# Optimization experiments

Hardware: AMD Instinct MI355X
Metric: run time of the kernel (lower is better)

Reference implementation:

```python
"""Hybrid diffusion / flow-matching backbone: DEPTH layers of a trunk with parallel head groups.

Each layer: adaLN-modulated sandwich RMSNorm around (a) a token-mixing sub-layer whose mixing width
is split between a multi-scale pooling mixer (PoolFormer style, 4 channel groups, windows 2/4/8/16,
centred, cumulative-sum form) and 2-D neighbourhood attention over the latent grid (NATTEN style,
min(8,ROWS) x 16 clamped window, learned 2-D relative position bias, plus all context keys in the same
softmax), concatenated into one output projection; and (b) a squared-ReLU MLP. Context tokens are an
un-noised prefix sharing all layer weights, modulated by c_ctx, and read only context tokens.

Inputs: x (BATCH, SEQ, D_MODEL), c (BATCH, D_MODEL), ctx (BATCH, CTX_LEN, D_MODEL), c_ctx (D_MODEL,),
plus per-layer parameters stacked on a leading DEPTH axis. Output: latent stream (BATCH, SEQ, D_MODEL).
"""
import jax, jax.numpy as jnp
from jax import lax
import numpy as np

D_MODEL = 1024
BATCH = 8
SEQ = 4096
DEPTH = 4

GRID_W = 64
CTX_LEN = 256
MIX_WIDTH = D_MODEL
POOL_WIDTH = MIX_WIDTH // 2
N_POOL_GROUPS = 4
POOL_GROUP_DIM = POOL_WIDTH // N_POOL_GROUPS
POOL_WINDOWS = (2, 4, 8, 16)
ATTN_WIDTH = MIX_WIDTH - POOL_WIDTH
N_HEADS = 8
HEAD_DIM = ATTN_WIDTH // N_HEADS
NA_KH = 8
NA_KW = 16
NA_QB = 16
NA_KB = 32
NA_NCB = GRID_W // NA_QB
D_FF = 4 * D_MODEL
N_MOD = 6
EPS = 1e-6


def _rmsnorm(x, g):
    x32 = x.astype(jnp.float32)
    y = x32 * lax.rsqrt(jnp.mean(x32 * x32, axis=-1, keepdims=True) + EPS)
    return (y * g.astype(jnp.float32)).astype(x.dtype)


def _modulate(x, gain, shift, scale):
    return _rmsnorm(x, gain) * (1 + scale) + shift


def _project(h, w_in_l):
    p = h @ w_in_l
    B, L, _ = p.shape
    u = p[..., :POOL_WIDTH]
    q, k, v = jnp.split(p[..., POOL_WIDTH:], 3, axis=-1)
    shp = (B, L, N_HEADS, HEAD_DIM)
    return u, q.reshape(shp), k.reshape(shp), v.reshape(shp)


def _pool_mixer(u, pool_w, pool_scale):
    B, L, _ = u.shape
    u32 = u.reshape(B, L, N_POOL_GROUPS, POOL_GROUP_DIM).astype(jnp.float32)
    cs = jnp.concatenate([jnp.zeros_like(u32[:, :1]), jnp.cumsum(u32, axis=1)], axis=1)
    t = jnp.arange(L)
    diffs = []
    for g, w in enumerate(POOL_WINDOWS):
        lo = w // 2
        hi = w - 1 - lo
        start = jnp.clip(t - lo, 0, L)
        end = jnp.clip(t + hi + 1, 0, L)
        count = (end - start).astype(jnp.float32)[None, :, None]
        diffs.append((cs[:, end, g] - cs[:, start, g]) / count - u32[:, :, g])
    d = jnp.stack(diffs, axis=2).astype(u.dtype)
    y = jnp.einsum('blgc,gcd->blgd', d, pool_w)
    return y.reshape(B, L, POOL_WIDTH) * pool_scale


def _na_column_tables():
    qcol = np.arange(GRID_W).reshape(NA_NCB, NA_QB)
    q_start = np.clip(qcol - NA_KW // 2, 0, GRID_W - NA_KW)
    kc0 = np.clip(np.arange(NA_NCB) * NA_QB - NA_KW // 2, 0, GRID_W - NA_KB)
    col_idx = kc0[:, None] + np.arange(NA_KB)
    kc = col_idx[:, None, :]
    mask = (kc >= q_start[:, :, None]) & (kc < q_start[:, :, None] + NA_KW)
    dc = np.clip(kc - qcol[:, :, None] + NA_KW - 1, 0, 2 * NA_KW - 2)
    return col_idx.astype(np.int32), mask, dc.astype(np.int32)


def _neighbourhood_attention(q, k, v, k_ctx, v_ctx, rpb):
    B, L, H, Dh = q.shape
    rows = L // GRID_W
    kh = min(NA_KH, rows)
    col_np, mask_np, dc_np = _na_column_tables()
    col_idx = jnp.asarray(col_np)
    col_mask = jnp.asarray(mask_np)[:, :, None, :]
    dc_idx = jnp.asarray(dc_np)[:, :, None, :]
    qg = q.reshape(B, rows, GRID_W, H, Dh)
    kg = k.reshape(B, rows, GRID_W, H, Dh)
    vg = v.reshape(B, rows, GRID_W, H, Dh)
    scale = Dh ** -0.5
    n_loc = kh * NA_KB

    def row_block(r):
        rs = jnp.clip(r - kh // 2, 0, rows - kh)
        q_r = lax.dynamic_index_in_dim(qg, r, axis=1, keepdims=False).reshape(B, NA_NCB, NA_QB, H, Dh)
        k_b = lax.dynamic_slice_in_dim(kg, rs, kh, axis=1)[:, :, col_idx]
        v_b = lax.dynamic_slice_in_dim(vg, rs, kh, axis=1)[:, :, col_idx]
        s_loc = jnp.einsum('bnqhd,brnkhd->bhnqrk', q_r, k_b).astype(jnp.float32) * scale
        dr_idx = rs + jnp.arange(kh) - r + (NA_KH - 1)
        bias = rpb[:, dr_idx[None, None, :, None], dc_idx]
        s_loc = jnp.where(col_mask, s_loc + bias.astype(jnp.float32), -jnp.inf)
        s_ctx = jnp.einsum('bnqhd,bkhd->bhnqk', q_r, k_ctx).astype(jnp.float32) * scale
        s = jnp.concatenate([s_loc.reshape(B, H, NA_NCB, NA_QB, n_loc), s_ctx], axis=-1)
        p = jax.nn.softmax(s, axis=-1).astype(v.dtype)
        p_loc = p[..., :n_loc].reshape(B, H, NA_NCB, NA_QB, kh, NA_KB)
        p_ctx = p[..., n_loc:]
        o = (jnp.einsum('bhnqrk,brnkhd->bnqhd', p_loc, v_b)
             + jnp.einsum('bhnqk,bkhd->bnqhd', p_ctx, v_ctx))
        return o.reshape(B, GRID_W, H, Dh)

    out = lax.map(row_block, jnp.arange(rows))
    return jnp.moveaxis(out, 0, 1).reshape(B, L, H * Dh)


def _context_attention(q, k, v):
    B, C, H, Dh = q.shape
    s = jnp.einsum('bqhd,bkhd->bhqk', q, k).astype(jnp.float32) * (Dh ** -0.5)
    p = jax.nn.softmax(s, axis=-1).astype(v.dtype)
    return jnp.einsum('bhqk,bkhd->bqhd', p, v).reshape(B, C, H * Dh)


def _sq_relu_mlp(h, w1, w2):
    return jnp.square(jax.nn.relu(h @ w1)) @ w2


def setup_inputs(seed: int = 0) -> dict:
    key = jax.random.key(seed)
    ks = jax.random.split(key, 17)
    D = D_MODEL
    nrm = jax.random.normal
    return {
        'x': nrm(ks[0], (BATCH, SEQ, D), jnp.float32),
        'c': nrm(ks[1], (BATCH, D), jnp.float32),
        'ctx': nrm(ks[2], (BATCH, CTX_LEN, D), jnp.float32),
        'c_ctx': nrm(ks[3], (D,), jnp.float32),
        'w_mod': nrm(ks[4], (DEPTH, D, N_MOD * D), jnp.float32) * (0.5 * D ** -0.5),
        'b_mod': nrm(ks[5], (DEPTH, N_MOD * D), jnp.float32) * 0.02,
        'g_pre_mix': 1.0 + 0.1 * nrm(ks[6], (DEPTH, D), jnp.float32),
        'g_post_mix': 1.0 + 0.1 * nrm(ks[7], (DEPTH, D), jnp.float32),
        'g_pre_mlp': 1.0 + 0.1 * nrm(ks[8], (DEPTH, D), jnp.float32),
        'g_post_mlp': 1.0 + 0.1 * nrm(ks[9], (DEPTH, D), jnp.float32),
        'w_in': nrm(ks[10], (DEPTH, D, POOL_WIDTH + 3 * ATTN_WIDTH), jnp.float32) * D ** -0.5,
        'pool_w': nrm(ks[11], (DEPTH, N_POOL_GROUPS, POOL_GROUP_DIM, POOL_GROUP_DIM), jnp.float32) * POOL_GROUP_DIM ** -0.5,
        'pool_scale': 1.0 + 0.1 * nrm(ks[12], (DEPTH, POOL_WIDTH), jnp.float32),
        'rpb': 0.1 * nrm(ks[13], (DEPTH, N_HEADS, 2 * NA_KH - 1, 2 * NA_KW - 1), jnp.float32),
        'w_out': nrm(ks[14], (DEPTH, MIX_WIDTH, D), jnp.float32) * MIX_WIDTH ** -0.5,
        'w_mlp_in': nrm(ks[15], (DEPTH, D, D_FF), jnp.float32) * D ** -0.5,
        'w_mlp_out': nrm(ks[16], (DEPTH, D_FF, D), jnp.float32) * D_FF ** -0.5,
    }


def reference(x, c, ctx, c_ctx, w_mod, b_mod, g_pre_mix, g_post_mix, g_pre_mlp, g_post_mlp,
              w_in, pool_w, pool_scale, rpb, w_out, w_mlp_in, w_mlp_out):
    for l in range(DEPTH):
        last = l == DEPTH - 1
        mod_x = (jax.nn.silu(c) @ w_mod[l] + b_mod[l])[:, None, :]
        mod_c = jax.nn.silu(c_ctx) @ w_mod[l] + b_mod[l]
        sh1, sc1, gt1, sh2, sc2, gt2 = jnp.split(mod_x, N_MOD, axis=-1)
        csh1, csc1, cgt1, csh2, csc2, cgt2 = jnp.split(mod_c, N_MOD, axis=-1)

        h_x = _modulate(x, g_pre_mix[l], sh1, sc1)
        h_c = _modulate(ctx, g_pre_mix[l], csh1, csc1)
        u_x, q_x, k_x, v_x = _project(h_x, w_in[l])
        u_c, q_c, k_c, v_c = _project(h_c, w_in[l])
        attn_x = _neighbourhood_attention(q_x, k_x, v_x, k_c, v_c, rpb[l])
        mix_x = jnp.concatenate([_pool_mixer(u_x, pool_w[l], pool_scale[l]), attn_x], axis=-1) @ w_out[l]
        x = x + gt1 * _rmsnorm(mix_x, g_post_mix[l])
        y_x = _sq_relu_mlp(_modulate(x, g_pre_mlp[l], sh2, sc2), w_mlp_in[l], w_mlp_out[l])
        x = x + gt2 * _rmsnorm(y_x, g_post_mlp[l])

        if not last:
            attn_c = _context_attention(q_c, k_c, v_c)
            mix_c = jnp.concatenate([_pool_mixer(u_c, pool_w[l], pool_scale[l]), attn_c], axis=-1) @ w_out[l]
            ctx = ctx + cgt1 * _rmsnorm(mix_c, g_post_mix[l])
            y_c = _sq_relu_mlp(_modulate(ctx, g_pre_mlp[l], csh2, csc2), w_mlp_in[l], w_mlp_out[l])
            ctx = ctx + cgt2 * _rmsnorm(y_c, g_post_mlp[l])
    return x
```

## Files before the change

kernel.hip:

```cpp
#include <hip/hip_runtime.h>
#include <hip/hip_cooperative_groups.h>
#include <cstdio>
#include <cstdint>
namespace cg = cooperative_groups;

#ifndef MK_SPLIT
#define MK_SPLIT 0
#endif

#ifndef PROBE_DUP
#define PROBE_DUP 0
#endif
#define LAS __attribute__((address_space(3)))
typedef unsigned short bf16_t;
typedef short bf16x8 __attribute__((ext_vector_type(8)));
typedef float f32x4 __attribute__((ext_vector_type(4)));
typedef float f32x2 __attribute__((ext_vector_type(2)));
typedef unsigned u32x4 __attribute__((ext_vector_type(4)));
typedef unsigned u32x2 __attribute__((ext_vector_type(2)));

constexpr int DM = 1024, NB = 8, SEQ = 4096, CT = 256, DEPTH = 4, FF = 4096, NIN = 2048;
constexpr int ML = NB * SEQ, MC = NB * CT, MT = ML + MC;
constexpr int NMOD = 6 * DM;
constexpr int VTP = MT + 128;
// ... 197 lines not shown
__device__ __forceinline__ unsigned xb_xcc_id() { return (unsigned)__builtin_amdgcn_s_getreg((3 << 11) | 20) & 0xFu; }
#define XB_SPIN(cond, bar) do { unsigned _sp = 0; while (cond) { __builtin_amdgcn_s_sleep(1); \
    if ((++_sp & 255u) == 0u) { if (xb_ld(&(bar)[XB_TMO])) break; if (_sp > XB_SPIN_CAP) { atomicAdd(&(bar)[XB_TMO], 1u); break; } } } } while (0)
struct XcdBarrier { unsigned* bar; unsigned x; volatile LAS unsigned* st; };
__device__ __forceinline__ XcdBarrier xcd_barrier_post(unsigned* bar, volatile LAS unsigned* st) {
    XcdBarrier b; b.bar = bar; b.x = xb_xcc_id(); b.st = st;
    if (threadIdx.x == 0) (void)xb_add(&bar[XB_XCNT(b.x)], 1u);
    return b;
}
__device__ __forceinline__ void xcd_barrier_complete(unsigned* bar, unsigned x, unsigned& nloc, unsigned& nx) {
    const unsigned G = gridDim.x * gridDim.y * gridDim.z;
    unsigned sum, cnt, mine, sp = 0u;
    for (;;) {
        sum = 0u; cnt = 0u; mine = 0u;
#pragma unroll
        for (unsigned j = 0; j < 16; ++j) { const unsigned c = xb_ld(&bar[XB_XCNT(j)]); sum += c; cnt += (c > 0u) ? 1u : 0u; mine = (j == x) ? c : mine; }
        if (sum == G) break;
        __builtin_amdgcn_s_sleep(1);
        if ((++sp & 255u) == 0u) { if (xb_ld(&bar[XB_TMO])) break; if (sp > XB_SPIN_CAP) { atomicAdd(&bar[XB_TMO], 1u); break; } }
    }
    nloc = mine > 0u ? mine : 1u; nx = cnt > 0u ? cnt : 1u;
}
__device__ __forceinline__ void xcd_barrier(const XcdBarrier& b) {
    asm volatile("s_waitcnt vmcnt(0)" ::: "memory");
    __syncthreads();
    if (threadIdx.x == 0) {
        unsigned* bar = b.bar;
        __builtin_amdgcn_s_waitcnt(0);
        unsigned nloc = b.st[0], nx = b.st[1];
        if (nloc == 0u) { xcd_barrier_complete(bar, b.x, nloc, nx); b.st[0] = nloc; b.st[1] = nx; }
        const unsigned old = xb_add(&bar[XB_XSUB(b.x)], 1u);
        const unsigned gen = old / nloc;
        if (old + 1u == (gen + 1u) * nloc) {
            __builtin_amdgcn_fence(__ATOMIC_RELEASE, "agent");
            asm volatile("s_waitcnt vmcnt(0)" ::: "memory");
            const unsigned og = xb_add(&bar[XB_TOP], 1u);
            const unsigned tg = og / nx;
            if (og + 1u == (tg + 1u) * nx) xb_add(&bar[XB_TOPGEN], 1u);
            else XB_SPIN(xb_ld(&bar[XB_TOPGEN]) == tg, bar);
            __builtin_amdgcn_fence(__ATOMIC_ACQUIRE, "agent");
            xb_add(&bar[XB_XGEN(b.x)], 1u);
            asm volatile("s_waitcnt vmcnt(0)" ::: "memory");
        } else {
            XB_SPIN(xb_ld(&bar[XB_XGEN(b.x)]) == gen, bar);
            __builtin_amdgcn_fence(__ATOMIC_ACQUIRE, "agent");
            asm volatile("s_waitcnt vmcnt(0)" ::: "memory");
        }
    }
    __syncthreads();
}

struct Params {
    const float* in[17];
    float* out; unsigned char* ws;
    int ph_lo, ph_hi;
};
enum { I_X = 0, I_C, I_CTX, I_CCTX, I_WMOD, I_BMOD, I_GPREMIX, I_GPOSTMIX, I_GPREMLP, I_GPOSTMLP, I_WIN, I_POOLW, I_POOLS, I_RPB, I_WOUT, I_W1, I_W2 };

__device__ __forceinline__ void transpose_item(const float* W, int ldw, bf16_t* WT, int ldt, int kofs, int nblk, LAS float* scr, int item, int lane) {
    const int kb = item / nblk, nb = item % nblk, k0 = 64 * kb, n0 = 32 * nb;
#pragma unroll 8
    for (int i = 0; i < 32; ++i) { const int kk = 2 * i + (lane >> 5); scr[kk * 33 + (lane & 31)] = W[(size_t)(k0 + kk) * ldw + n0 + (lane & 31)]; }
    LDS_WAIT(); asm volatile("" ::: "memory");
    const int c = lane & 7;
#pragma unroll
    for (int j = 0; j < 4; ++j) { const int n = (lane >> 3) + 8 * j; const LAS float* s = scr + (8 * c) * 33 + n;
        u32x4 o; o.x = cvt_pk_bf16(s[0 * 33], s[1 * 33]); o.y = cvt_pk_bf16(s[2 * 33], s[3 * 33]); o.z = cvt_pk_bf16(s[4 * 33], s[5 * 33]); o.w = cvt_pk_bf16(s[6 * 33], s[7 * 33]);
        *(u32x4*)(WT + (size_t)(n0 + n) * ldt + kofs + k0 + 8 * c) = o; }
    LDS_WAIT(); asm volatile("" ::: "memory");
}

__device__ __forceinline__ float silu_f(float v) { return v / (1.f + __expf(-v)); }

__device__ __forceinline__ void mod_item(const Params& p, LAS unsigned char* lds, int item, int tid, int wave, int lane) {
    LAS float* sv = (LAS float*)lds;
    LAS float* part = (LAS float*)(lds + 36864);
    const int l = item / 24, j0 = (item % 24) * 256;
    for (int i = tid; i < 9 * 1024; i += NTHR) { const int r = i >> 10, k = i & 1023; const float v = (r < 8) ? p.in[I_C][r * 1024 + k] : p.in[I_CCTX][k]; sv[i] = silu_f(v); }
    __syncthreads();
    f32x4 acc[9];
#pragma unroll
    for (int r = 0; r < 9; ++r) acc[r] = (f32x4){0.f, 0.f, 0.f, 0.f};
    const float* wp = p.in[I_WMOD] + (size_t)l * DM * NMOD + (size_t)(wave * 128) * NMOD + j0 + 4 * lane;
#pragma unroll 1
    for (int k8 = 0; k8 < 128; k8 += 8) {
        f32x4 wv[8];
#pragma unroll
        for (int u = 0; u < 8; ++u) wv[u] = *(const f32x4*)(wp + (size_t)(k8 + u) * NMOD);
#pragma unroll
        for (int u = 0; u < 8; ++u)
#pragma unroll
            for (int r = 0; r < 9; ++r) { const float s = sv[r * 1024 + wave * 128 + k8 + u]; acc[r] += wv[u] * s; }
    }
#pragma unroll
    for (int r = 0; r < 9; ++r) *(LAS f32x4*)(part + (wave * 9 + r) * 256 + 4 * lane) = acc[r];
    __syncthreads();
    float* mod = (float*)(p.ws + WS_MOD) + (size_t)l * 9 * NMOD;
    for (int i = tid; i < 9 * 256; i += NTHR) { const int r = i >> 8, j = i & 255; float s = p.in[I_BMOD][l * NMOD + j0 + j];
#pragma unroll
        for (int w = 0; w < 8; ++w) s += part[(w * 9 + r) * 256 + j];
        mod[r * NMOD + j0 + j] = s; }
    __syncthreads();
}

__device__ __forceinline__ void weff_item(const Params& p, LAS unsigned char* lds, int item, int tid, int wave, int lane) {
    LAS float* pw = (LAS float*)lds;
    LAS float* wo = (LAS float*)(lds + 128 * 129 * 4);
    const int l = item >> 6, g = (item >> 4) & 3, n0 = (item & 15) * 64;
    const float* pwg = p.in[I_POOLW] + ((size_t)l * 4 + g) * 128 * 128;
    for (int i = tid; i < 128 * 128; i += NTHR) pw[(i >> 7) * 129 + (i & 127)] = pwg[i];
    const float* wog = p.in[I_WOUT] + (size_t)l * DM * DM + (size_t)(g * 128) * DM + n0;
    const float* psg = p.in[I_POOLS] + l * 512 + g * 128;
    for (int i = tid; i < 128 * 64; i += NTHR) { const int d = i >> 6, n = i & 63; wo[i] = wog[(size_t)d * DM + n] * psg[d]; }
    __syncthreads();
    float acc[16];
#pragma unroll
    for (int c = 0; c < 16; ++c) acc[c] = 0.f;
    const int n = lane, cb = wave * 16;
#pragma unroll 4
    for (int d = 0; d < 128; ++d) { const float w = wo[d * 64 + n];
#pragma unroll
        for (int c = 0; c < 16; ++c) acc[c] += pw[(cb + c) * 129 + d] * w; }
    bf16_t* dst = (bf16_t*)(p.ws + WS_WOUT) + (size_t)l * DM * DM + (size_t)(n0 + n) * DM + g * 128 + cb;
    u32x4 o0, o1;
    o0.x = cvt_pk_bf16(acc[0], acc[1]); o0.y = cvt_pk_bf16(acc[2], acc[3]); o0.z = cvt_pk_bf16(acc[4], acc[5]); o0.w = cvt_pk_bf16(acc[6], acc[7]);
    o1.x = cvt_pk_bf16(acc[8], acc[9]); o1.y = cvt_pk_bf16(acc[10], acc[11]); o1.z = cvt_pk_bf16(acc[12], acc[13]); o1.w = cvt_pk_bf16(acc[14], acc[15]);
    *(u32x4*)dst = o0; *(u32x4*)(dst + 8) = o1;
    __syncthreads();
}

__device__ __forceinline__ void phase_prologue(const Params& p, LAS unsigned char* lds, int G, int tid, int wave, int lane) {
    for (int it = blockIdx.x; it < DEPTH * 24; it += G) mod_item(p, lds, it, tid, wave, lane);
    for (int it = blockIdx.x; it < DEPTH * 64; it += G) weff_item(p, lds, it, tid, wave, lane);
    LAS float* scr = (LAS float*)(lds + wave * 16384);
    const int gw = blockIdx.x * NWAVES + wave, NGW = G * NWAVES;
    constexpr int I_IN = 16 * 64, I_O = 8 * 32, I_1 = 16 * 128, I_2 = 64 * 32, I_L = I_IN + I_O + I_1 + I_2;
    for (int it = gw; it < DEPTH * I_L; it += NGW) {
        const int l = it / I_L; int r = it % I_L;
        if (r < I_IN) { transpose_item(p.in[I_WIN] + (size_t)l * DM * NIN, NIN, (bf16_t*)(p.ws + WS_WIN) + (size_t)l * NIN * DM, DM, 0, NIN / 32, scr, r, lane); continue; } r -= I_IN;
        if (r < I_O) { transpose_item(p.in[I_WOUT] + (size_t)l * DM * DM + (size_t)512 * DM, DM, (bf16_t*)(p.ws + WS_WOUT) + (size_t)l * DM * DM, DM, 512, DM / 32, scr, r, lane); continue; } r -= I_O;
        if (r < I_1) { transpose_item(p.in[I_W1] + (size_t)l * DM * FF, FF, (bf16_t*)(p.ws + WS_W1) + (size_t)l * FF * DM, DM, 0, FF / 32, scr, r, lane); continue; } r -= I_1;
        transpose_item(p.in[I_W2] + (size_t)l * FF * DM, DM, (bf16_t*)(p.ws + WS_W2) + (size_t)l * DM * FF, FF, 0, DM / 32, scr, r, lane);
    }
}

struct RowArgs {
    const void* xlat; const void* xctx; bool xin_f32;
    void* olat; void* octx; bool xout_f32;
    const float* gpost; const float* mod_cur;
    int gate_off;
    const float* gpre; const float* mod_nxt; int sh_off, sc_off;
    int nrows; bool has_y, write_xn, ctx_split;
};
__device__ __forceinline__ void phase_rows(const Params& p, const RowArgs& a, int G, int wave, int lane) {
    bf16_t* XN = (bf16_t*)(p.ws + WS_XN);
    const int gw = blockIdx.x * NWAVES + wave, NGW = G * NWAVES;
    f32x4 gpo[4], gpr[4];
#pragma unroll
    for (int j = 0; j < 4; ++j) { const int c = 4 * lane + 256 * j;
        gpo[j] = a.has_y ? *(const f32x4*)(a.gpost + c) : (f32x4){0.f, 0.f, 0.f, 0.f};
        gpr[j] = a.write_xn ? *(const f32x4*)(a.gpre + c) : (f32x4){0.f, 0.f, 0.f, 0.f}; }
    const int nfull = (a.nrows / 2) / NGW, rest = a.nrows - 2 * nfull * NGW; const bool single = rest <= NGW;
    const int nit = nfull + (rest > 0 ? (single ? 1 : (rest / 2 + NGW - 1) / NGW) : 0);
#pragma unroll 1
    for (int it = 0; it < nit; ++it) {
        const bool tail = it >= nfull; const int mpr = gw + it * NGW;
        const int m0 = (tail && single) ? 2 * nfull * NGW + gw : 2 * mpr, d1 = (tail && single) ? 0 : DM;
        if (tail && (single ? gw >= rest : mpr >= a.nrows / 2)) break;
        const bool isl = m0 < ML; const int rb = isl ? (m0 >> 12) : 8;
        const size_t xoff = isl ? (size_t)m0 * DM : (size_t)(m0 - ML) * DM;
        const void* xrb = isl ? a.xlat : a.xctx; void* xob = isl ? a.olat : a.octx;
        bf16_t* xn = XN + (size_t)m0 * DM;
        const size_t moff = (size_t)rb * NMOD;
        f32x4 v[2][4], y[2][4], gt[4], sh[4], sc[4];
        if (a.xin_f32) {
#pragma unroll
            for (int u = 0; u < 2; ++u)
#pragma unroll
                for (int j = 0; j < 4; ++j) v[u][j] = *(const f32x4*)((const float*)xrb + xoff + u * d1 + 4 * lane + 256 * j);
        } else {
#pragma unroll
            for (int u = 0; u < 2; ++u)
#pragma unroll
                for (int j = 0; j < 4; ++j) { const u32x2 xw = *(const u32x2*)((const bf16_t*)xrb + xoff + u * d1 + 4 * lane + 256 * j); v[u][j] = (f32x4){bf_lo(xw.x), bf_hi(xw.x), bf_lo(xw.y), bf_hi(xw.y)}; }
        }
        if (a.has_y) {
            if (isl || !a.ctx_split) {
#pragma unroll
                for (int u = 0; u < 2; ++u)
#pragma unroll
                    for (int j = 0; j < 4; ++j) { const u32x2 yw = *(const u32x2*)(xn + u * d1 + 4 * lane + 256 * j); y[u][j] = (f32x4){bf_lo(yw.x), bf_hi(yw.x), bf_lo(yw.y), bf_hi(yw.y)}; }
            } else {
                const float* part = (const float*)p.out;
#pragma unroll
                for (int u = 0; u < 2; ++u)
#pragma unroll
                    for (int j = 0; j < 4; ++j) { const float* pp = part + (size_t)(m0 - ML) * DM + u * d1 + 4 * lane + 256 * j; f32x4 s = *(const f32x4*)pp;
#pragma unroll
                        for (int k = 1; k < pg8::KSPLIT; ++k) s += *(const f32x4*)(pp + (size_t)k * MC * DM);
                        y[u][j] = s; }
            }
#pragma unroll
            for (int j = 0; j < 4; ++j) gt[j] = *(const f32x4*)(a.mod_cur + moff + a.gate_off + 4 * lane + 256 * j);
        }
        if (a.write_xn) {
#pragma unroll
            for (int j = 0; j < 4; ++j) { sh[j] = *(const f32x4*)(a.mod_nxt + moff + a.sh_off + 4 * lane + 256 * j); sc[j] = *(const f32x4*)(a.mod_nxt + moff + a.sc_off + 4 * lane + 256 * j); }
        }
        __builtin_amdgcn_sched_barrier(0);
        if (a.has_y) {
#pragma unroll
            for (int u = 0; u < 2; ++u) {
                float s = 0.f;
#pragma unroll
                for (int j = 0; j < 4; ++j) s += (y[u][j][0] * y[u][j][0] + y[u][j][1] * y[u][j][1]) + (y[u][j][2] * y[u][j][2] + y[u][j][3] * y[u][j][3]);
                const float rstd = rsqrtf(wave_sum(s) * (1.f / DM) + EPS);
#pragma unroll
                for (int j = 0; j < 4; ++j) { v[u][j] = v[u][j] + gt[j] * (y[u][j] * rstd * gpo[j]);
                    if (a.xout_f32) *(f32x4*)((float*)xob + xoff + u * d1 + 4 * lane + 256 * j) = v[u][j];
                    else { u32x2 w; w.x = cvt_pk_bf16(v[u][j][0], v[u][j][1]); w.y = cvt_pk_bf16(v[u][j][2], v[u][j][3]); *(u32x2*)((bf16_t*)xob + xoff + u * d1 + 4 * lane + 256 * j) = w;
                        v[u][j] = (f32x4){bf_lo(w.x), bf_hi(w.x), bf_lo(w.y), bf_hi(w.y)}; } } }
        }
        if (a.write_xn) {
#pragma unroll
            for (int u = 0; u < 2; ++u) {
                float s2 = 0.f;
#pragma unroll
                for (int j = 0; j < 4; ++j) s2 += (v[u][j][0] * v[u][j][0] + v[u][j][1] * v[u][j][1]) + (v[u][j][2] * v[u][j][2] + v[u][j][3] * v[u][j][3]);
                const float rstd = rsqrtf(wave_sum(s2) * (1.f / DM) + EPS);
#pragma unroll
                for (int j = 0; j < 4; ++j) { const f32x4 h = (v[u][j] * rstd * gpr[j]) * (sc[j] + 1.f) + sh[j];
                    u32x2 w; w.x = cvt_pk_bf16(h[0], h[1]); w.y = cvt_pk_bf16(h[2], h[3]);
                    *(u32x2*)(xn + u * d1 + 4 * lane + 256 * j) = w; } }
        }
    }
}

constexpr float LOG2E = 1.4426950408889634f;
constexpr int RPB_PITCH = 64, RPB_OFF = 16;

constexpr int AT_KC = 0, AT_VC = 32768;
constexpr int AT_KL = 0, AT_VL = 73728, AT_VLP = 1280, AT_RPB = AT_VL + 64 * AT_VLP;
static_assert(AT_RPB + 15 * 64 * 4 <= LDS_BYTES - 16, "attention LDS map");
__device__ __forceinline__ int kswz(int key) { return ((key >> 1) & 1) | (((key >> 3) & 3) << 1); }

template <bool LOC, int NCH, int C0>
__device__ __forceinline__ void attn_half(const LAS unsigned char* lds, int kaddr0, int kaddr1, int kcs, int vrow, int vchunk0, int vcs, int vpitch_dt,
                                          const LAS float* bp, int elo, const bf16x8 q0, const bf16x8 q1, float& mx, float& lsum, f32x4 (&o)[4], int g, int qi) {
    constexpr float SC = 0.125f * LOG2E;
    float s[NCH][8];
    bf16x8 kf[2][4];
#define AH_LDK(c, bufi) do { kf[bufi][0] = *(const LAS bf16x8*)(lds + kaddr0 + (C0 + (c)) * kcs); kf[bufi][1] = *(const LAS bf16x8*)(lds + kaddr1 + (C0 + (c)) * kcs); \
        kf[bufi][2] = *(const LAS bf16x8*)(lds + kaddr0 + (C0 + (c)) * kcs + 512); kf[bufi][3] = *(const LAS bf16x8*)(lds + kaddr1 + (C0 + (c)) * kcs + 512); } while (0)
    AH_LDK(0, 0);
#pragma unroll
    for (int c = 0; c < NCH; ++c) {
        if (c < NCH - 1) AH_LDK(c + 1, (c + 1) & 1);
        __builtin_amdgcn_sched_barrier(0);
        f32x4 t0 = (f32x4){0.f, 0.f, 0.f, 0.f}, t1 = (f32x4){0.f, 0.f, 0.f, 0.f};
        t0 = __builtin_amdgcn_mfma_f32_16x16x32_bf16(kf[c & 1][0], q0, t0, 0, 0, 0); t1 = __builtin_amdgcn_mfma_f32_16x16x32_bf16(kf[c & 1][2], q0, t1, 0, 0, 0);
        t0 = __builtin_amdgcn_mfma_f32_16x16x32_bf16(kf[c & 1][1], q1, t0, 0, 0, 0); t1 = __builtin_amdgcn_mfma_f32_16x16x32_bf16(kf[c & 1][3], q1, t1, 0, 0, 0);
#pragma unroll
        for (int e = 0; e < 8; ++e) { const float a = (e < 4) ? t0[e] : t1[e - 4];
            if (LOC) { const float bv = bp[(C0 + c) * RPB_PITCH + e]; const bool ok = (e >= elo) && (e < elo + 16); s[c][e] = ok ? (a * SC + bv) : -INFINITY; }
            else s[c][e] = a * SC; }
        __builtin_amdgcn_sched_barrier(0);
    }
#undef AH_LDK
    float m2 = mx;
#pragma unroll
    for (int c = 0; c < NCH; ++c)
#pragma unroll
        for (int e = 0; e < 8; ++e) m2 = fmaxf(m2, s[c][e]);
    m2 = fmaxf(m2, __shfl_xor(m2, 16)); m2 = fmaxf(m2, __shfl_xor(m2, 32));
    const float alpha = __builtin_amdgcn_exp2f(mx - m2);
    mx = m2; lsum *= alpha;
#pragma unroll
    for (int dt = 0; dt < 4; ++dt) o[dt] = o[dt] * alpha;
    bf16x8 vf[2][4];
#define AH_LDV(c, bufi) do { const int vaddr = vrow + (((vchunk0 + (C0 + (c)) * vcs + g) ^ qi) << 4); _Pragma("unroll") for (int dt = 0; dt < 4; ++dt) vf[bufi][dt] = *(const LAS bf16x8*)(lds + vaddr + dt * vpitch_dt); } while (0)
    AH_LDV(0, 0);
#pragma unroll
    for (int c = 0; c < NCH; ++c) {
        if (c < NCH - 1) AH_LDV(c + 1, (c + 1) & 1);
        __builtin_amdgcn_sched_barrier(0);
        float pe[8];
#pragma unroll
        for (int e = 0; e < 8; ++e) { pe[e] = __builtin_amdgcn_exp2f(s[c][e] - mx); lsum += pe[e]; }
        u32x4 pw; pw.x = cvt_pk_bf16(pe[0], pe[1]); pw.y = cvt_pk_bf16(pe[2], pe[3]); pw.z = cvt_pk_bf16(pe[4], pe[5]); pw.w = cvt_pk_bf16(pe[6], pe[7]);
        const bf16x8 pb = __builtin_bit_cast(bf16x8, pw);
#pragma unroll
        for (int dt = 0; dt < 4; ++dt) o[dt] = __builtin_amdgcn_mfma_f32_16x16x32_bf16(vf[c & 1][dt], pb, o[dt], 0, 0, 0);
        __builtin_amdgcn_sched_barrier(0);
    }
#undef AH_LDV
}

__device__ __forceinline__ void attn_store(bf16_t* MIX, int qtok, int h, int g, float lsum, const f32x4 (&o)[4]) {
    lsum += __shfl_xor(lsum, 16); lsum += __shfl_xor(lsum, 32);
    const float inv = 1.f / lsum;
    bf16_t* op = MIX + (size_t)qtok * DM + 512 + h * 64 + 4 * g;
#pragma unroll
    for (int dt = 0; dt < 4; ++dt) { u32x2 w; w.x = cvt_pk_bf16(o[dt][0] * inv, o[dt][1] * inv); w.y = cvt_pk_bf16(o[dt][2] * inv, o[dt][3] * inv); *(u32x2*)(op + 16 * dt) = w; }
}

__device__ __forceinline__ void phase_mixer(const Params& p, LAS unsigned char* lds, int l, bool with_ctx, int G, int tid, int wave, int lane, int rep_attn, int rep_pool) {
    const bf16_t* PB = (const bf16_t*)(p.ws + WS_PB); const bf16_t* VT = (const bf16_t*)(p.ws + WS_VT); bf16_t* MIX = (bf16_t*)(p.ws + WS_MIX);
    const int gw = blockIdx.x * NWAVES + wave, NGW = G * NWAVES;
    const int qi = lane & 15, g = lane >> 4, kap = 8 * (qi >> 2) + (qi & 3);
#pragma unroll 1
    for (int ra = 0; ra < rep_attn; ++ra)
#pragma unroll 1
    for (int I = blockIdx.x; I < 64 * 32; I += G) {
        const int x = I & 7, t = I >> 3, j = t & 31, rho = t >> 5, pr = rho * 8 + x, b = pr >> 3, h = pr & 7;
        const int r0 = 2 * j, rs0 = min(max(r0 - 4, 0), 56);
        const int r = r0 + (wave >> 2), n = wave & 3, rs = min(max(r - 4, 0), 56), kc0 = min(max(16 * n - 8, 0), 32);
        const int qc = 16 * n + qi, qs = min(max(qc - 8, 0), 48);
        const int sel = (j - 2 * rho) & 31;
        const int npass = (with_ctx && sel < 2) ? 2 : 1;
        {
            u32x4 kreg[4], vreg[4];
            const bf16_t* ksrc = PB + (size_t)(ML + b * CT + (tid >> 3)) * PBW + 1024 + h * 64 + (tid & 7) * 8;
            const bf16_t* vsrc = VT + (size_t)(h * 64 + (tid >> 5)) * VTP + ML + b * CT + (tid & 31) * 8;
#pragma unroll
            for (int ps = 0; ps < 4; ++ps) { kreg[ps] = *(const u32x4*)(ksrc + (size_t)(ps * 64) * PBW); vreg[ps] = *(const u32x4*)(vsrc + (size_t)(ps * 16) * VTP); }
            __builtin_amdgcn_sched_barrier(0);
#pragma unroll
            for (int ps = 0; ps < 4; ++ps) { const int key = ps * 64 + (tid >> 3), d = ps * 16 + (tid >> 5);
                *(LAS u32x4*)(lds + AT_KC + key * 128 + ((((tid & 7) ^ kswz(key))) << 4)) = kreg[ps];
                *(LAS u32x4*)(lds + AT_VC + d * 512 + ((((tid & 31) ^ (d & 15))) << 4)) = vreg[ps]; }
        }
        __syncthreads();
        float mxA = -INFINITY, lA = 0.f; f32x4 oA[4]; bf16x8 qA0, qA1;
        {
            const int kl = kap, ka0 = AT_KC + kl * 128 + ((g ^ kswz(kl)) << 4), ka1 = AT_KC + kl * 128 + (((g + 4) ^ kswz(kl)) << 4);
            const int vrow = AT_VC + qi * 512;
#pragma unroll 1
            for (int ps = 0; ps < npass; ++ps) {
                const int qtok = (ps == 0) ? (b * SEQ + r * 64 + 16 * n + qi) : (ML + b * CT + 16 * (sel * 8 + wave) + qi);
                const bf16_t* qp = PB + (size_t)qtok * PBW + 512 + h * 64 + 8 * g;
                const bf16x8 q0 = *(const bf16x8*)qp, q1 = *(const bf16x8*)(qp + 32);
                float mx = -INFINITY, ls = 0.f; f32x4 o[4];
#pragma unroll
                for (int dt = 0; dt < 4; ++dt) o[dt] = (f32x4){0.f, 0.f, 0.f, 0.f};
                attn_half<false, 4, 0>(lds, ka0, ka1, 32 * 128, vrow, 0, 4, 16 * 512, nullptr, 0, q0, q1, mx, ls, o, g, qi);
                attn_half<false, 4, 4>(lds, ka0, ka1, 32 * 128, vrow, 0, 4, 16 * 512, nullptr, 0, q0, q1, mx, ls, o, g, qi);
                if (ps == 0) { mxA = mx; lA = ls; qA0 = q0; qA1 = q1;
#pragma unroll
                    for (int dt = 0; dt < 4; ++dt) oA[dt] = o[dt]; }
                else attn_store(MIX, qtok, h, g, ls, o);
            }
        }
        __syncthreads();
        {
            const int tok0 = b * SEQ + rs0 * 64;
            const bf16_t* ksrc = PB + (size_t)(tok0 + (tid >> 3)) * PBW + 1024 + h * 64 + (tid & 7) * 8;
            u32x4 kreg[9], vreg[9];
#pragma unroll
            for (int ps = 0; ps < 9; ++ps) { const int idx = ps * 512 + tid, d = idx / 72, ch = idx - d * 72;
                kreg[ps] = *(const u32x4*)(ksrc + (size_t)(ps * 64) * PBW);
                vreg[ps] = *(const u32x4*)(VT + (size_t)(h * 64 + d) * VTP + tok0 + ch * 8); }
            __builtin_amdgcn_sched_barrier(0);
#pragma unroll
            for (int ps = 0; ps < 9; ++ps) { const int key = ps * 64 + (tid >> 3), idx = ps * 512 + tid, d = idx / 72, ch = idx - d * 72;
                *(LAS u32x4*)(lds + AT_KL + key * 128 + ((((tid & 7) ^ kswz(key))) << 4)) = kreg[ps];
                *(LAS u32x4*)(lds + AT_VL + d * AT_VLP + ((ch ^ (d & 15)) << 4)) = vreg[ps]; }
            LAS float* rp = (LAS float*)(lds + AT_RPB);
            for (int i = tid; i < 15 * RPB_PITCH; i += NTHR) { const int row = i >> 6, cc = (i & 63) - RPB_OFF; rp[i] = (cc >= 0 && cc < 31) ? p.in[I_RPB][(size_t)(l * 8 + h) * 15 * 31 + row * 31 + cc] * LOG2E : 0.f; }
        }
        __syncthreads();
        {
            const int kl = (rs - rs0) * 64 + kc0 + kap, ka0 = AT_KL + kl * 128 + ((g ^ kswz(kl)) << 4), ka1 = AT_KL + kl * 128 + (((g + 4) ^ kswz(kl)) << 4);
            const int vrow = AT_VL + qi * AT_VLP, vch0 = (rs - rs0) * 8 + (kc0 >> 3);
            const LAS float* bp = (const LAS float*)(lds + AT_RPB) + (rs - r + 7) * RPB_PITCH + RPB_OFF + (kc0 + 8 * g - qc + 15);
            attn_half<true, 4, 0>(lds, ka0, ka1, 64 * 128, vrow, vch0, 8, 16 * AT_VLP, bp, qs - kc0 - 8 * g, qA0, qA1, mxA, lA, oA, g, qi);
            attn_half<true, 4, 4>(lds, ka0, ka1, 64 * 128, vrow, vch0, 8, 16 * AT_VLP, bp, qs - kc0 - 8 * g, qA0, qA1, mxA, lA, oA, g, qi);
            attn_store(MIX, b * SEQ + r * 64 + 16 * n + qi, h, g, lA, oA);
        }
        __syncthreads();
    }
    const int nrun = (with_ctx ? MT : ML) / 16;
    const int grp = lane >> 4, lo = 1 << grp, hi = lo - 1;
#pragma unroll 1
    for (int rp = 0; rp < rep_pool; ++rp)
#pragma unroll 1
    for (int run = gw; run < nrun; run += NGW) {
        const int tok0 = run * 16; const bool isl = tok0 < ML;
        const int base = isl ? (tok0 & ~(SEQ - 1)) : (ML + ((tok0 - ML) & ~(CT - 1))), len = isl ? SEQ : CT, t0 = tok0 - base;
        u32x4 w[31];
#pragma unroll
        for (int i = 0; i < 31; ++i) { const int tt = min(max(t0 - 8 + i, 0), len - 1); w[i] = *(const u32x4*)(PB + (size_t)(base + tt) * PBW + 8 * lane); }
#pragma unroll
        for (int o = 0; o < 16; ++o) {
            const int t = t0 + o, st = max(t - lo, 0), en = min(t + hi + 1, len);
            float acc[8];
#pragma unroll
            for (int e = 0; e < 8; ++e) acc[e] = 0.f;
#pragma unroll
            for (int i = 0; i < 16; ++i) { const int tt = t + i - 8; const float wt = (tt >= st && tt < en) ? 1.f : 0.f; const u32x4 ww = w[o + i];
                acc[0] += wt * bf_lo(ww.x); acc[1] += wt * bf_hi(ww.x); acc[2] += wt * bf_lo(ww.y); acc[3] += wt * bf_hi(ww.y);
                acc[4] += wt * bf_lo(ww.z); acc[5] += wt * bf_hi(ww.z); acc[6] += wt * bf_lo(ww.w); acc[7] += wt * bf_hi(ww.w); }
            const float ic = 1.f / (float)(en - st);
            const u32x4 sw = w[o + 8];
            u32x4 ov; ov.x = cvt_pk_bf16(acc[0] * ic - bf_lo(sw.x), acc[1] * ic - bf_hi(sw.x)); ov.y = cvt_pk_bf16(acc[2] * ic - bf_lo(sw.y), acc[3] * ic - bf_hi(sw.y));
            ov.z = cvt_pk_bf16(acc[4] * ic - bf_lo(sw.z), acc[5] * ic - bf_hi(sw.z)); ov.w = cvt_pk_bf16(acc[6] * ic - bf_lo(sw.w), acc[7] * ic - bf_hi(sw.w));
            *(u32x4*)(MIX + (size_t)(tok0 + o) * DM + 8 * lane) = ov;
        }
    }
    __syncthreads();
}

constexpr int NPHASE = 2 + 7 * DEPTH;
__global__ void __launch_bounds__(NTHR) fwd_kernel(Params p) {
    extern __shared__ __attribute__((aligned(16))) unsigned char lds_raw[];
    LAS unsigned char* lds = (LAS unsigned char*)lds_raw;
    const int G = gridDim.x;
    const int ph_hi = p.ph_hi;
    volatile LAS unsigned* xst = (volatile LAS unsigned*)(lds + LDS_BYTES - 16);
    if (threadIdx.x < 4) xst[threadIdx.x] = 0u;
    unsigned* const xbar = (unsigned*)(p.ws + WS_BAR);
    if (blockIdx.x == 0) for (int i = threadIdx.x; i < XCD_BAR_WORDS; i += NTHR) __hip_atomic_store(&xbar[i], 0u, __ATOMIC_RELAXED, __HIP_MEMORY_SCOPE_AGENT);
    __syncthreads();
    XcdBarrier xb; xb.bar = xbar; xb.x = 0; xb.st = xst;
    bool xb_posted = false;
    for (int ph = p.ph_lo; ph < ph_hi; ++ph) {
#if PROBE_DUP
        int ptype = -1; if (ph == 0) ptype = 0; else if (ph >= 2) { const int s_ = (ph - 2) % 7; ptype = (s_ == 0) ? 2 : (s_ == 1) ? 1 : (s_ == 2) ? 3 : (s_ == 4) ? 4 : (s_ == 5) ? 5 : -1; }
        const int nrep = (ptype >= 0 && ((PROBE_DUP >> ptype) & 1)) ? 2 : 1;
        for (int rep = 0; rep < nrep; ++rep) {
        if (rep) __syncthreads();
#endif
        int z = 0; asm volatile("s_mov_b32 %0, 0" : "=s"(z));
        Params q;
#pragma unroll
        for (int i = 0; i < 17; ++i) q.in[i] = p.in[i] + z;
        q.out = p.out + z; q.ws = p.ws + z; q.ph_lo = 0; q.ph_hi = 0;
        const int tid = threadIdx.x + z, lane = tid & 63, wave = __builtin_amdgcn_readfirstlane(tid >> 6);
        const float* mod = (const float*)(q.ws + WS_MOD);
        bf16_t* XN = (bf16_t*)(q.ws + WS_XN);
        bf16_t* ctxr = (bf16_t*)(q.ws + WS_CTXR); bf16_t* xres = (bf16_t*)(q.ws + WS_XR);
        if (ph == 0) phase_prologue(q, lds, G, tid, wave, lane);
        else if (ph == 1) {
            RowArgs a{}; a.xlat = q.in[I_X]; a.xctx = q.in[I_CTX]; a.xin_f32 = true; a.nrows = MT; a.has_y = false; a.write_xn = true;
            a.gpre = q.in[I_GPREMIX]; a.mod_nxt = mod; a.sh_off = 0; a.sc_off = DM;
            phase_rows(q, a, G, wave, lane);
        } else {
            const int l = (ph - 2) / 7, s = (ph - 2) % 7; const bool last = (l == DEPTH - 1);
            const int nMrows = last ? ML / 256 : MT / 256;
            if (s == 0) {
                pg8::Gemm g{XN, (const bf16_t*)(q.ws + WS_WIN) + (size_t)l * NIN * DM, DM, 6};
                pg8::StaticOrder S; S.init(MT / 256, 8, G, (int)blockIdx.x);
                pg8::Epi<0> E{(bf16_t*)(q.ws + WS_PB), (bf16_t*)(q.ws + WS_VT), nullptr};
                pg8::gemm_phase<pg8::Epi<0>, true>(lds, g, S, E, tid);
            } else if (s == 1) {
                phase_mixer(q, lds, l, !last, G, tid, wave, lane, 1 + ((PROBE_DUP >> 8) & 1), 1 + ((PROBE_DUP >> 6) & 1));
            } else if (s == 2) {
                pg8::Gemm g{(const bf16_t*)(q.ws + WS_MIX), (const bf16_t*)(q.ws + WS_WOUT) + (size_t)l * DM * DM, DM, 1 << 30};
                pg8::StaticOrder S; S.init(ML / 256, 4, G, (int)blockIdx.x, last ? 0 : MC / 256);
                pg8::Epi<1> E{XN, nullptr, q.out};
                pg8::gemm_phase<pg8::Epi<1>, true>(lds, g, S, E, tid);
            } else if (s == 3) {
                RowArgs a{}; a.xlat = (l == 0) ? (const void*)q.in[I_X] : (const void*)xres; a.xctx = (l == 0) ? (const void*)q.in[I_CTX] : (const void*)ctxr; a.xin_f32 = (l == 0); a.olat = xres; a.octx = ctxr; a.xout_f32 = false;
                a.gpost = q.in[I_GPOSTMIX] + l * DM; a.mod_cur = mod + (size_t)l * 9 * NMOD; a.gate_off = 2 * DM;
                a.gpre = q.in[I_GPREMLP] + l * DM; a.mod_nxt = a.mod_cur; a.sh_off = 3 * DM; a.sc_off = 4 * DM;
                a.nrows = nMrows * 256; a.has_y = true; a.write_xn = true; a.ctx_split = true;
                phase_rows(q, a, G, wave, lane);
            } else if (s == 4) {
                pg8::Gemm g{XN, (const bf16_t*)(q.ws + WS_W1) + (size_t)l * FF * DM, DM, 1 << 30};
                pg8::StaticOrder S; S.init(nMrows, 16, G, (int)blockIdx.x);
                pg8::Epi<2> E{(bf16_t*)(q.ws + WS_H), nullptr, nullptr};
                pg8::gemm_phase<pg8::Epi<2>, true>(lds, g, S, E, tid);
            } else if (s == 5) {
                pg8::Gemm g{(const bf16_t*)(q.ws + WS_H), (const bf16_t*)(q.ws + WS_W2) + (size_t)l * DM * FF, FF, 1 << 30};
                pg8::StaticOrder S; S.init(ML / 256, 4, G, (int)blockIdx.x, last ? 0 : MC / 256);
                pg8::Epi<1> E{XN, nullptr, q.out};
                pg8::gemm_phase<pg8::Epi<1>, true>(lds, g, S, E, tid);
            } else {
                RowArgs a{}; a.xlat = xres; a.xctx = ctxr; a.xin_f32 = false; a.olat = last ? (void*)q.out : (void*)xres; a.octx = ctxr; a.xout_f32 = last;
                a.gpost = q.in[I_GPOSTMLP] + l * DM; a.mod_cur = mod + (size_t)l * 9 * NMOD; a.gate_off = 5 * DM;
                a.nrows = nMrows * 256; a.has_y = true; a.write_xn = !last; a.ctx_split = true;
                if (!last) { a.gpre = q.in[I_GPREMIX] + (l + 1) * DM; a.mod_nxt = mod + (size_t)(l + 1) * 9 * NMOD; a.sh_off = 0; a.sc_off = DM; }
                phase_rows(q, a, G, wave, lane);
            }
        }
#if PROBE_DUP
        }
#endif
        if (ph + 1 < ph_hi) {
            if (!xb_posted) { cg::this_grid().sync(); xb = xcd_barrier_post(xbar, xst); xb_posted = true; }
            else { xcd_barrier(xb); if (PROBE_DUP & 128) xcd_barrier(xb); }
        }
    }
}

extern "C" void kernel_launch(void* const* d_in, const int* in_sizes, int n_in, void* d_out, int out_size, void* d_ws, size_t ws_size, hipStream_t stream) {
    static int grid = 0;
    if (grid == 0) {
        if (n_in != 17 || in_sizes[0] != ML * DM || out_size != ML * DM || ws_size < WS_END) { fprintf(stderr, "kernel_launch: unexpected shapes (n_in %d, in0 %d, out %d, ws %zu)\n", n_in, n_in > 0 ? in_sizes[0] : -1, out_size, ws_size); grid = -1; return; }
        int dev = 0, cus = 0, per_cu = 0;
        (void)hipGetDevice(&dev);
        (void)hipDeviceGetAttribute(&cus, hipDeviceAttributeMultiprocessorCount, dev);
        if (hipFuncSetAttribute((const void*)fwd_kernel, hipFuncAttributeMaxDynamicSharedMemorySize, LDS_BYTES) != hipSuccess) { fprintf(stderr, "kernel_launch: hipFuncSetAttribute failed\n"); grid = -1; return; }
        if (hipOccupancyMaxActiveBlocksPerMultiprocessor(&per_cu, (const void*)fwd_kernel, NTHR, LDS_BYTES) != hipSuccess || per_cu < 1) { fprintf(stderr, "kernel_launch: occupancy query says %d\n", per_cu); per_cu = 1; }
        (void)hipGetLastError();
        grid = cus * 1;
    }
    if (grid < 0) return;
    Params p{};
    for (int i = 0; i < 17; ++i) p.in[i] = (const float*)d_in[i];
    p.out = (float*)d_out; p.ws = (unsigned char*)d_ws;
#if MK_SPLIT
    for (int ph = 0; ph < NPHASE; ++ph) { p.ph_lo = ph; p.ph_hi = ph + 1; hipLaunchKernelGGL(fwd_kernel, dim3(grid), dim3(NTHR), LDS_BYTES, stream, p); }
#else
    p.ph_lo = 0; p.ph_hi = NPHASE;
    void* args[] = {&p};
    hipError_t e = hipLaunchCooperativeKernel((const void*)fwd_kernel, dim3(grid), dim3(NTHR), args, LDS_BYTES, stream);
    if (e != hipSuccess) fprintf(stderr, "cooperative launch failed: %s (grid %d)\n", hipGetErrorString(e), grid);
#endif
}
```

Measured before the change: 4.278 ms.

## Widen row-phase loads to 16 bytes, simplify row loop, merge attention halves

The row-norm phase now gives each lane 8 contiguous columns, so bf16 loads and stores are 16-byte vectors instead of 8-byte ones, and its row-pair loop drops the special single-row tail handling. The two templated 4-chunk attention calls become one 8-chunk call, so there is a single online-softmax rescale per query block instead of two. The trade-off is more live score registers (8x8 instead of 4x8), which may raise VGPR pressure or cause spills. The simpler loop also assumes an even row count.

```diff
diff --git a/kernel.hip b/kernel.hip
--- a/kernel.hip
+++ b/kernel.hip
@@ -373,22 +373,19 @@
     const float* gpre; const float* mod_nxt; int sh_off, sc_off;
     int nrows; bool has_y, write_xn, ctx_split;
 };
+__device__ __forceinline__ f32x4 bfx4_lo(u32x4 w) { return (f32x4){bf_lo(w.x), bf_hi(w.x), bf_lo(w.y), bf_hi(w.y)}; }
+__device__ __forceinline__ f32x4 bfx4_hi(u32x4 w) { return (f32x4){bf_lo(w.z), bf_hi(w.z), bf_lo(w.w), bf_hi(w.w)}; }
 __device__ __forceinline__ void phase_rows(const Params& p, const RowArgs& a, int G, int wave, int lane) {
     bf16_t* XN = (bf16_t*)(p.ws + WS_XN);
     const int gw = blockIdx.x * NWAVES + wave, NGW = G * NWAVES;
     f32x4 gpo[4], gpr[4];
 #pragma unroll
-    for (int j = 0; j < 4; ++j) { const int c = 4 * lane + 256 * j;
+    for (int j = 0; j < 4; ++j) { const int c = 8 * lane + 512 * (j >> 1) + 4 * (j & 1);
         gpo[j] = a.has_y ? *(const f32x4*)(a.gpost + c) : (f32x4){0.f, 0.f, 0.f, 0.f};
         gpr[j] = a.write_xn ? *(const f32x4*)(a.gpre + c) : (f32x4){0.f, 0.f, 0.f, 0.f}; }
-    const int nfull = (a.nrows / 2) / NGW, rest = a.nrows - 2 * nfull * NGW; const bool single = rest <= NGW;
-    const int nit = nfull + (rest > 0 ? (single ? 1 : (rest / 2 + NGW - 1) / NGW) : 0);
 #pragma unroll 1
-    for (int it = 0; it < nit; ++it) {
-        const bool tail = it >= nfull; const int mpr = gw + it * NGW;
-        const int m0 = (tail && single) ? 2 * nfull * NGW + gw : 2 * mpr, d1 = (tail && single) ? 0 : DM;
-        if (tail && (single ? gw >= rest : mpr >= a.nrows / 2)) break;
-        const bool isl = m0 < ML; const int rb = isl ? (m0 >> 12) : 8;
+    for (int mp = gw; mp < a.nrows / 2; mp += NGW) {
+        const int m0 = 2 * mp; const bool isl = m0 < ML; const int rb = isl ? (m0 >> 12) : 8;
         const size_t xoff = isl ? (size_t)m0 * DM : (size_t)(m0 - ML) * DM;
         const void* xrb = isl ? a.xlat : a.xctx; void* xob = isl ? a.olat : a.octx;
         bf16_t* xn = XN + (size_t)m0 * DM;
@@ -398,35 +395,35 @@
 #pragma unroll
             for (int u = 0; u < 2; ++u)
 #pragma unroll
-                for (int j = 0; j < 4; ++j) v[u][j] = *(const f32x4*)((const float*)xrb + xoff + u * d1 + 4 * lane + 256 * j);
+                for (int j = 0; j < 4; ++j) v[u][j] = *(const f32x4*)((const float*)xrb + xoff + u * DM + 8 * lane + 512 * (j >> 1) + 4 * (j & 1));
         } else {
 #pragma unroll
             for (int u = 0; u < 2; ++u)
 #pragma unroll
-                for (int j = 0; j < 4; ++j) { const u32x2 xw = *(const u32x2*)((const bf16_t*)xrb + xoff + u * d1 + 4 * lane + 256 * j); v[u][j] = (f32x4){bf_lo(xw.x), bf_hi(xw.x), bf_lo(xw.y), bf_hi(xw.y)}; }
+                for (int jb = 0; jb < 2; ++jb) { const u32x4 xw = *(const u32x4*)((const bf16_t*)xrb + xoff + u * DM + 8 * lane + 512 * jb); v[u][2 * jb] = bfx4_lo(xw); v[u][2 * jb + 1] = bfx4_hi(xw); }
         }
         if (a.has_y) {
             if (isl || !a.ctx_split) {
 #pragma unroll
                 for (int u = 0; u < 2; ++u)
 #pragma unroll
-                    for (int j = 0; j < 4; ++j) { const u32x2 yw = *(const u32x2*)(xn + u * d1 + 4 * lane + 256 * j); y[u][j] = (f32x4){bf_lo(yw.x), bf_hi(yw.x), bf_lo(yw.y), bf_hi(yw.y)}; }
+                    for (int jb = 0; jb < 2; ++jb) { const u32x4 yw = *(const u32x4*)(xn + u * DM + 8 * lane + 512 * jb); y[u][2 * jb] = bfx4_lo(yw); y[u][2 * jb + 1] = bfx4_hi(yw); }
             } else {
                 const float* part = (const float*)p.out;
 #pragma unroll
                 for (int u = 0; u < 2; ++u)
 #pragma unroll
-                    for (int j = 0; j < 4; ++j) { const float* pp = part + (size_t)(m0 - ML) * DM + u * d1 + 4 * lane + 256 * j; f32x4 s = *(const f32x4*)pp;
+                    for (int j = 0; j < 4; ++j) { const float* pp = part + (size_t)(m0 + u - ML) * DM + 8 * lane + 512 * (j >> 1) + 4 * (j & 1); f32x4 s = *(const f32x4*)pp;
 #pragma unroll
                         for (int k = 1; k < pg8::KSPLIT; ++k) s += *(const f32x4*)(pp + (size_t)k * MC * DM);
                         y[u][j] = s; }
             }
 #pragma unroll
-            for (int j = 0; j < 4; ++j) gt[j] = *(const f32x4*)(a.mod_cur + moff + a.gate_off + 4 * lane + 256 * j);
+            for (int j = 0; j < 4; ++j) gt[j] = *(const f32x4*)(a.mod_cur + moff + a.gate_off + 8 * lane + 512 * (j >> 1) + 4 * (j & 1));
         }
         if (a.write_xn) {
 #pragma unroll
-            for (int j = 0; j < 4; ++j) { sh[j] = *(const f32x4*)(a.mod_nxt + moff + a.sh_off + 4 * lane + 256 * j); sc[j] = *(const f32x4*)(a.mod_nxt + moff + a.sc_off + 4 * lane + 256 * j); }
+            for (int j = 0; j < 4; ++j) { const int c = 8 * lane + 512 * (j >> 1) + 4 * (j & 1); sh[j] = *(const f32x4*)(a.mod_nxt + moff + a.sh_off + c); sc[j] = *(const f32x4*)(a.mod_nxt + moff + a.sc_off + c); }
         }
         __builtin_amdgcn_sched_barrier(0);
         if (a.has_y) {
@@ -437,10 +434,16 @@
                 for (int j = 0; j < 4; ++j) s += (y[u][j][0] * y[u][j][0] + y[u][j][1] * y[u][j][1]) + (y[u][j][2] * y[u][j][2] + y[u][j][3] * y[u][j][3]);
                 const float rstd = rsqrtf(wave_sum(s) * (1.f / DM) + EPS);
 #pragma unroll
-                for (int j = 0; j < 4; ++j) { v[u][j] = v[u][j] + gt[j] * (y[u][j] * rstd * gpo[j]);
-                    if (a.xout_f32) *(f32x4*)((float*)xob + xoff + u * d1 + 4 * lane + 256 * j) = v[u][j];
-                    else { u32x2 w; w.x = cvt_pk_bf16(v[u][j][0], v[u][j][1]); w.y = cvt_pk_bf16(v[u][j][2], v[u][j][3]); *(u32x2*)((bf16_t*)xob + xoff + u * d1 + 4 * lane + 256 * j) = w;
-                        v[u][j] = (f32x4){bf_lo(w.x), bf_hi(w.x), bf_lo(w.y), bf_hi(w.y)}; } } }
+                for (int j = 0; j < 4; ++j) v[u][j] = v[u][j] + gt[j] * (y[u][j] * rstd * gpo[j]);
+                if (a.xout_f32) {
+#pragma unroll
+                    for (int j = 0; j < 4; ++j) *(f32x4*)((float*)xob + xoff + u * DM + 8 * lane + 512 * (j >> 1) + 4 * (j & 1)) = v[u][j];
+                } else {
+#pragma unroll
+                    for (int jb = 0; jb < 2; ++jb) { u32x4 w; w.x = cvt_pk_bf16(v[u][2 * jb][0], v[u][2 * jb][1]); w.y = cvt_pk_bf16(v[u][2 * jb][2], v[u][2 * jb][3]);
+                        w.z = cvt_pk_bf16(v[u][2 * jb + 1][0], v[u][2 * jb + 1][1]); w.w = cvt_pk_bf16(v[u][2 * jb + 1][2], v[u][2 * jb + 1][3]);
+                        *(u32x4*)((bf16_t*)xob + xoff + u * DM + 8 * lane + 512 * jb) = w; v[u][2 * jb] = bfx4_lo(w); v[u][2 * jb + 1] = bfx4_hi(w); }
+                } }
         }
         if (a.write_xn) {
 #pragma unroll
@@ -450,9 +453,9 @@
                 for (int j = 0; j < 4; ++j) s2 += (v[u][j][0] * v[u][j][0] + v[u][j][1] * v[u][j][1]) + (v[u][j][2] * v[u][j][2] + v[u][j][3] * v[u][j][3]);
                 const float rstd = rsqrtf(wave_sum(s2) * (1.f / DM) + EPS);
 #pragma unroll
-                for (int j = 0; j < 4; ++j) { const f32x4 h = (v[u][j] * rstd * gpr[j]) * (sc[j] + 1.f) + sh[j];
-                    u32x2 w; w.x = cvt_pk_bf16(h[0], h[1]); w.y = cvt_pk_bf16(h[2], h[3]);
-                    *(u32x2*)(xn + u * d1 + 4 * lane + 256 * j) = w; } }
+                for (int jb = 0; jb < 2; ++jb) { const f32x4 h0 = (v[u][2 * jb] * rstd * gpr[2 * jb]) * (sc[2 * jb] + 1.f) + sh[2 * jb], h1 = (v[u][2 * jb + 1] * rstd * gpr[2 * jb + 1]) * (sc[2 * jb + 1] + 1.f) + sh[2 * jb + 1];
+                    u32x4 w; w.x = cvt_pk_bf16(h0[0], h0[1]); w.y = cvt_pk_bf16(h0[2], h0[3]); w.z = cvt_pk_bf16(h1[0], h1[1]); w.w = cvt_pk_bf16(h1[2], h1[3]);
+                    *(u32x4*)(xn + u * DM + 8 * lane + 512 * jb) = w; } }
         }
     }
 }
@@ -465,32 +468,32 @@
 static_assert(AT_RPB + 15 * 64 * 4 <= LDS_BYTES - 16, "attention LDS map");
 __device__ __forceinline__ int kswz(int key) { return ((key >> 1) & 1) | (((key >> 3) & 3) << 1); }
 
-template <bool LOC, int NCH, int C0>
+template <bool LOC>
 __device__ __forceinline__ void attn_half(const LAS unsigned char* lds, int kaddr0, int kaddr1, int kcs, int vrow, int vchunk0, int vcs, int vpitch_dt,
                                           const LAS float* bp, int elo, const bf16x8 q0, const bf16x8 q1, float& mx, float& lsum, f32x4 (&o)[4], int g, int qi) {
     constexpr float SC = 0.125f * LOG2E;
-    float s[NCH][8];
+    float s[8][8];
     bf16x8 kf[2][4];
-#define AH_LDK(c, bufi) do { kf[bufi][0] = *(const LAS bf16x8*)(lds + kaddr0 + (C0 + (c)) * kcs); kf[bufi][1] = *(const LAS bf16x8*)(lds + kaddr1 + (C0 + (c)) * kcs); \
-        kf[bufi][2] = *(const LAS bf16x8*)(lds + kaddr0 + (C0 + (c)) * kcs + 512); kf[bufi][3] = *(const LAS bf16x8*)(lds + kaddr1 + (C0 + (c)) * kcs + 512); } while (0)
+#define AH_LDK(c, bufi) do { kf[bufi][0] = *(const LAS bf16x8*)(lds + kaddr0 + (c) * kcs); kf[bufi][1] = *(const LAS bf16x8*)(lds + kaddr1 + (c) * kcs); \
+        kf[bufi][2] = *(const LAS bf16x8*)(lds + kaddr0 + (c) * kcs + 512); kf[bufi][3] = *(const LAS bf16x8*)(lds + kaddr1 + (c) * kcs + 512); } while (0)
     AH_LDK(0, 0);
 #pragma unroll
-    for (int c = 0; c < NCH; ++c) {
-        if (c < NCH - 1) AH_LDK(c + 1, (c + 1) & 1);
+    for (int c = 0; c < 8; ++c) {
+        if (c < 7) AH_LDK(c + 1, (c + 1) & 1);
         __builtin_amdgcn_sched_barrier(0);
         f32x4 t0 = (f32x4){0.f, 0.f, 0.f, 0.f}, t1 = (f32x4){0.f, 0.f, 0.f, 0.f};
         t0 = __builtin_amdgcn_mfma_f32_16x16x32_bf16(kf[c & 1][0], q0, t0, 0, 0, 0); t1 = __builtin_amdgcn_mfma_f32_16x16x32_bf16(kf[c & 1][2], q0, t1, 0, 0, 0);
         t0 = __builtin_amdgcn_mfma_f32_16x16x32_bf16(kf[c & 1][1], q1, t0, 0, 0, 0); t1 = __builtin_amdgcn_mfma_f32_16x16x32_bf16(kf[c & 1][3], q1, t1, 0, 0, 0);
 #pragma unroll
         for (int e = 0; e < 8; ++e) { const float a = (e < 4) ? t0[e] : t1[e - 4];
-            if (LOC) { const float bv = bp[(C0 + c) * RPB_PITCH + e]; const bool ok = (e >= elo) && (e < elo + 16); s[c][e] = ok ? (a * SC + bv) : -INFINITY; }
+            if (LOC) { const float bv = bp[c * RPB_PITCH + e]; const bool ok = (e >= elo) && (e < elo + 16); s[c][e] = ok ? (a * SC + bv) : -INFINITY; }
             else s[c][e] = a * SC; }
         __builtin_amdgcn_sched_barrier(0);
     }
 #undef AH_LDK
     float m2 = mx;
 #pragma unroll
-    for (int c = 0; c < NCH; ++c)
+    for (int c = 0; c < 8; ++c)
 #pragma unroll
         for (int e = 0; e < 8; ++e) m2 = fmaxf(m2, s[c][e]);
     m2 = fmaxf(m2, __shfl_xor(m2, 16)); m2 = fmaxf(m2, __shfl_xor(m2, 32));
@@ -499,11 +502,11 @@
 #pragma unroll
     for (int dt = 0; dt < 4; ++dt) o[dt] = o[dt] * alpha;
     bf16x8 vf[2][4];
-#define AH_LDV(c, bufi) do { const int vaddr = vrow + (((vchunk0 + (C0 + (c)) * vcs + g) ^ qi) << 4); _Pragma("unroll") for (int dt = 0; dt < 4; ++dt) vf[bufi][dt] = *(const LAS bf16x8*)(lds + vaddr + dt * vpitch_dt); } while (0)
+#define AH_LDV(c, bufi) do { const int vaddr = vrow + (((vchunk0 + (c) * vcs + g) ^ qi) << 4); _Pragma("unroll") for (int dt = 0; dt < 4; ++dt) vf[bufi][dt] = *(const LAS bf16x8*)(lds + vaddr + dt * vpitch_dt); } while (0)
     AH_LDV(0, 0);
 #pragma unroll
-    for (int c = 0; c < NCH; ++c) {
-        if (c < NCH - 1) AH_LDV(c + 1, (c + 1) & 1);
+    for (int c = 0; c < 8; ++c) {
+        if (c < 7) AH_LDV(c + 1, (c + 1) & 1);
         __builtin_amdgcn_sched_barrier(0);
         float pe[8];
 #pragma unroll
@@ -564,8 +567,7 @@
                 float mx = -INFINITY, ls = 0.f; f32x4 o[4];
 #pragma unroll
                 for (int dt = 0; dt < 4; ++dt) o[dt] = (f32x4){0.f, 0.f, 0.f, 0.f};
-                attn_half<false, 4, 0>(lds, ka0, ka1, 32 * 128, vrow, 0, 4, 16 * 512, nullptr, 0, q0, q1, mx, ls, o, g, qi);
-                attn_half<false, 4, 4>(lds, ka0, ka1, 32 * 128, vrow, 0, 4, 16 * 512, nullptr, 0, q0, q1, mx, ls, o, g, qi);
+                attn_half<false>(lds, ka0, ka1, 32 * 128, vrow, 0, 4, 16 * 512, nullptr, 0, q0, q1, mx, ls, o, g, qi);
                 if (ps == 0) { mxA = mx; lA = ls; qA0 = q0; qA1 = q1;
 #pragma unroll
                     for (int dt = 0; dt < 4; ++dt) oA[dt] = o[dt]; }
@@ -594,8 +596,7 @@
             const int kl = (rs - rs0) * 64 + kc0 + kap, ka0 = AT_KL + kl * 128 + ((g ^ kswz(kl)) << 4), ka1 = AT_KL + kl * 128 + (((g + 4) ^ kswz(kl)) << 4);
             const int vrow = AT_VL + qi * AT_VLP, vch0 = (rs - rs0) * 8 + (kc0 >> 3);
             const LAS float* bp = (const LAS float*)(lds + AT_RPB) + (rs - r + 7) * RPB_PITCH + RPB_OFF + (kc0 + 8 * g - qc + 15);
-            attn_half<true, 4, 0>(lds, ka0, ka1, 64 * 128, vrow, vch0, 8, 16 * AT_VLP, bp, qs - kc0 - 8 * g, qA0, qA1, mxA, lA, oA, g, qi);
-            attn_half<true, 4, 4>(lds, ka0, ka1, 64 * 128, vrow, vch0, 8, 16 * AT_VLP, bp, qs - kc0 - 8 * g, qA0, qA1, mxA, lA, oA, g, qi);
+            attn_half<true>(lds, ka0, ka1, 64 * 128, vrow, vch0, 8, 16 * AT_VLP, bp, qs - kc0 - 8 * g, qA0, qA1, mxA, lA, oA, g, qi);
             attn_store(MIX, b * SEQ + r * 64 + 16 * n + qi, h, g, lA, oA);
         }
         __syncthreads();
```

Result: no change. 4.206 ms (-1.7%).
